# Kernel tuning notes

Measured on AMD Instinct MI355X. Metric: run time of the kernel, lower is better.

## Reference

```python
"""Two layers of a hybrid diffusion / flow-matching trunk (parallel gated branches:
bidirectional chunkwise retention, multi-head latent attention, Fourier channel-group
mixing; each branch SiLU-gated Mamba-style, merged by per-channel sigmoid gates, one
output projection, adaLN modulation, context as an un-noised prefix of the same trunk).

Inputs:
  x_prompt    (BATCH, SEQ, D_MODEL)            context tokens of new requests (group i)
  x_sample    (DEC_BATCH, DEC_SEQ, D_MODEL)    noisy latent tokens on a GRID_W-wide grid (group ii)
  cache_ckv   (DEC_BATCH, DEPTH, PAST_LEN, KV_LORA)   cached normalised MLA KV latents of the context
  cache_krope (DEC_BATCH, DEPTH, PAST_LEN, D_ROPE)    cached MLA decoupled rotary keys of the context (no position)
  state_ret   (DEC_BATCH, DEPTH, 2, H_RET, DK_RET, DV_RET)  final context retention states (fwd, bwd)
  c           (DEC_BATCH, D_MODEL)   conditioning vector of the denoising requests
  c_ctx       (D_MODEL,)             learned conditioning vector of context tokens
  followed by the per-layer weights (leading dim DEPTH) and the final norm gain.

Returns the tuple (y_prompt, y_sample, new_ckv, new_krope, new_ret):
  y_prompt  (BATCH, SEQ, D_MODEL)
  y_sample  (DEC_BATCH, DEC_SEQ, D_MODEL)
  new_ckv   (BATCH, DEPTH, SEQ, KV_LORA)
  new_krope (BATCH, DEPTH, SEQ, D_ROPE)
  new_ret   (BATCH, DEPTH, 2, H_RET, DK_RET, DV_RET)
"""
import jax, jax.numpy as jnp
from jax import lax
import numpy as np

D_MODEL = 1024
BATCH = 32
SEQ = 256
DEPTH = 2
DEC_BATCH = 4
DEC_SEQ = 1024
PAST_LEN = 512

GRID_W = 64
EPS = 1e-6
H_RET = 4
DK_RET = 64
DV_RET = 128
RET_W = H_RET * DV_RET
RET_CHUNK = 64
H_MLA = 8
Q_LORA = 384
KV_LORA = 256
D_NOPE = 64
D_ROPE = 32
D_VMLA = 64
MLA_W = H_MLA * D_VMLA
ROPE_BASE = 10000.0
Q_BLOCK = 128
F_GROUPS = 4
F_GROUP_W = 128
FOURIER_W = F_GROUPS * F_GROUP_W
N_BRANCH = 3
BRANCH_W = 512
SPLITS = [H_RET * DK_RET, H_RET * DK_RET, RET_W, RET_W,
          Q_LORA, KV_LORA, D_ROPE, MLA_W,
          FOURIER_W, FOURIER_W,
          N_BRANCH * D_MODEL]
IN_W = 256 + 256 + 512 + 512 + 384 + 256 + 32 + 512 + 512 + 512 + 3 * D_MODEL


def rms_norm(x, g):
    xf = x.astype(jnp.float32)
    y = xf * lax.rsqrt(jnp.mean(xf * xf, axis=-1, keepdims=True) + EPS)
    return (y * g.astype(jnp.float32)).astype(x.dtype)


def head_norm(o):
    of = o.astype(jnp.float32)
    mu = jnp.mean(of, axis=-1, keepdims=True)
    var = jnp.mean((of - mu) ** 2, axis=-1, keepdims=True)
    return ((of - mu) * lax.rsqrt(var + EPS)).astype(o.dtype)


def axial_rope(x):
    T = x.shape[1]
    rows = T // GRID_W
    row = jnp.repeat(jnp.arange(rows), GRID_W)
    col = jnp.tile(jnp.arange(GRID_W), rows)
    half = D_ROPE // 2
    nfreq = half // 2
    inv = ROPE_BASE ** (-jnp.arange(nfreq, dtype=jnp.float32) / nfreq)

    def rot(xa, pos):
        ang = pos.astype(jnp.float32)[:, None] * inv[None, :]
        cos = jnp.cos(ang)[None, :, None, :]
        sin = jnp.sin(ang)[None, :, None, :]
        x1, x2 = xa[..., :nfreq], xa[..., nfreq:]
        return jnp.concatenate([x1 * cos - x2 * sin, x1 * sin + x2 * cos], axis=-1)

    xf = x.astype(jnp.float32)
    out = jnp.concatenate([rot(xf[..., :half], row), rot(xf[..., half:], col)], axis=-1)
    return out.astype(x.dtype)


def retention_dir(q, k, v, log_gamma, s0):
    B, T, H, dk = q.shape
    dv = v.shape[-1]
    C = RET_CHUNK
    n = T // C
    dt = q.dtype
    lg = log_gamma.astype(jnp.float32)
    i = jnp.arange(C, dtype=jnp.float32)
    diff = i[:, None] - i[None, :]
    dmask = jnp.where(diff[None] >= 0,
                      jnp.exp(jnp.maximum(diff, 0.0)[None] * lg[:, None, None]), 0.0).astype(dt)
    xi = jnp.exp((i[:, None] + 1.0) * lg[None, :]).astype(dt)
    zeta = jnp.exp((C - 1.0 - i)[:, None] * lg[None, :]).astype(dt)
    chunk_decay = jnp.exp(C * lg).astype(dt)
    qc = q.reshape(B, n, C, H, dk)
    kc = k.reshape(B, n, C, H, dk)
    vc = v.reshape(B, n, C, H, dv)
    scores = jnp.einsum('bnihd,bnjhd->bnhij', qc, kc) * dmask[None, None]
    o_intra = jnp.einsum('bnhij,bnjhe->bnihe', scores, vc)
    kv = jnp.einsum('bnjhd,jh,bnjhe->nbhde', kc, zeta, vc)

    def step(s, kv_n):
        return s * chunk_decay[None, :, None, None] + kv_n, s

    s_final, s_before = lax.scan(step, s0.astype(dt), kv)
    o_cross = jnp.einsum('bnihd,nbhde->bnihe', qc, s_before) * xi[None, None, :, :, None]
    return (o_intra + o_cross).reshape(B, T, H, dv), s_final


def mla_attend(q_nope, q_rope, k_nope, k_rope, v):
    B, Tq, H, _ = q_nope.shape
    nb = Tq // Q_BLOCK
    scale = (D_NOPE + D_ROPE) ** -0.5

    def to_blocks(t):
        return t.reshape(B, nb, Q_BLOCK, H, t.shape[-1]).transpose(1, 0, 2, 3, 4)

    def block(qs):
        qn, qr = qs
        s = jnp.einsum('bqhd,bkhd->bhqk', qn, k_nope) + jnp.einsum('bqhd,bkd->bhqk', qr, k_rope)
        p = jax.nn.softmax(s.astype(jnp.float32) * scale, axis=-1).astype(v.dtype)
        return jnp.einsum('bhqk,bkhd->bqhd', p, v)

    o = lax.map(block, (to_blocks(q_nope), to_blocks(q_rope)))
    return o.transpose(1, 0, 2, 3, 4).reshape(B, Tq, H, v.shape[-1])


def fourier_mix(u):
    B, T, _ = u.shape
    ug = u.astype(jnp.float32).reshape(B, T, F_GROUPS, F_GROUP_W)
    f = jnp.fft.fft2(ug, axes=(1, 3)).real * ((T * F_GROUP_W) ** -0.5)
    return f.reshape(B, T, FOURIER_W).astype(u.dtype)


def layer(x, cvec, ctx, norm_g, w_mod, b_mod, w_in, ret_logit, q_norm_g, w_q_up,
          kv_norm_g, w_kv_up, w_branch, w_out):
    B, T, _ = x.shape
    mod = jax.nn.silu(cvec) @ w_mod + b_mod
    shift, scale, gate = jnp.split(mod[:, None, :], 3, axis=-1)
    h = rms_norm(x, norm_g) * (1 + scale) + shift
    split_at = np.cumsum(SPLITS)[:-1].tolist()
    rq, rk, rv, rz, q_lat, kv_lat, k_r, mz, fu, fz, gl = jnp.split(h @ w_in, split_at, axis=-1)

    rq = rq.reshape(B, T, H_RET, DK_RET)
    rk = rk.reshape(B, T, H_RET, DK_RET) * (DK_RET ** -0.5)
    rv = rv.reshape(B, T, H_RET, DV_RET)
    log_g = jax.nn.log_sigmoid(ret_logit.astype(jnp.float32))
    if ctx is None:
        s0f = jnp.zeros((B, H_RET, DK_RET, DV_RET), x.dtype)
        s0b = s0f
    else:
        ctx_ckv, ctx_kr, ctx_ret = ctx
        s0f, s0b = ctx_ret[:, 0], ctx_ret[:, 1]
    o_fw, s_f = retention_dir(rq, rk, rv, log_g[0], s0f)
    o_bw, s_b = retention_dir(rq[:, ::-1], rk[:, ::-1], rv[:, ::-1], log_g[1], s0b)
    o_r = head_norm(o_fw + o_bw[:, ::-1]).reshape(B, T, RET_W)

    q = (rms_norm(q_lat, q_norm_g) @ w_q_up).reshape(B, T, H_MLA, D_NOPE + D_ROPE)
    q_nope, q_rope = q[..., :D_NOPE], q[..., D_NOPE:]
    ckv = rms_norm(kv_lat, kv_norm_g)
    if ctx is None:
        keys_ckv, keys_kr = ckv, k_r
    else:
        q_rope = axial_rope(q_rope)
        keys_ckv = jnp.concatenate([ctx_ckv.astype(ckv.dtype), ckv], axis=1)
        keys_kr = jnp.concatenate([ctx_kr.astype(k_r.dtype),
                                   axial_rope(k_r[:, :, None, :])[:, :, 0]], axis=1)
    kv = (keys_ckv @ w_kv_up).reshape(B, -1, H_MLA, D_NOPE + D_VMLA)
    o_m = mla_attend(q_nope, q_rope, kv[..., :D_NOPE], keys_kr, kv[..., D_NOPE:]).reshape(B, T, MLA_W)

    o_f = fourier_mix(fu)

    branches = jnp.stack([o_r * jax.nn.silu(rz), o_m * jax.nn.silu(mz), o_f * jax.nn.silu(fz)], axis=2)
    proj = jnp.einsum('btnw,nwd->btnd', branches, w_branch)
    merged = jnp.sum(proj * jax.nn.sigmoid(gl.reshape(B, T, N_BRANCH, D_MODEL)), axis=2)
    x = x + gate * (merged @ w_out)
    new = (ckv, k_r, jnp.stack([s_f, s_b], axis=1)) if ctx is None else None
    return x, new


def setup_inputs(seed: int = 0) -> dict:
    key = jax.random.key(seed)
    ks = jax.random.split(key, 20)
    f32 = jnp.float32
    nrm = lambda k, shape, s: jax.random.normal(k, shape, f32) * s
    gam = 1.0 - 2.0 ** (-5.0 - jnp.arange(H_RET, dtype=f32))
    logit = jnp.log(gam) - jnp.log1p(-gam)
    return {
        "x_prompt": nrm(ks[0], (BATCH, SEQ, D_MODEL), 1.0),
        "x_sample": nrm(ks[1], (DEC_BATCH, DEC_SEQ, D_MODEL), 1.0),
        "cache_ckv": nrm(ks[2], (DEC_BATCH, DEPTH, PAST_LEN, KV_LORA), 1.0),
        "cache_krope": nrm(ks[3], (DEC_BATCH, DEPTH, PAST_LEN, D_ROPE), 1.0),
        "state_ret": nrm(ks[4], (DEC_BATCH, DEPTH, 2, H_RET, DK_RET, DV_RET), 0.5),
        "c": nrm(ks[5], (DEC_BATCH, D_MODEL), 1.0),
        "c_ctx": nrm(ks[6], (D_MODEL,), 1.0),
        "norm_g": 1.0 + nrm(ks[7], (DEPTH, D_MODEL), 0.02),
        "w_mod": nrm(ks[8], (DEPTH, D_MODEL, 3 * D_MODEL), 0.3 * D_MODEL ** -0.5),
        "b_mod": nrm(ks[9], (DEPTH, 3 * D_MODEL), 0.01),
        "w_in": nrm(ks[10], (DEPTH, D_MODEL, IN_W), D_MODEL ** -0.5),
        "ret_decay_logit": logit[None, None, :] + nrm(ks[11], (DEPTH, 2, H_RET), 0.05),
        "q_norm_g": 1.0 + nrm(ks[12], (DEPTH, Q_LORA), 0.02),
        "w_q_up": nrm(ks[13], (DEPTH, Q_LORA, H_MLA * (D_NOPE + D_ROPE)), Q_LORA ** -0.5),
        "kv_norm_g": 1.0 + nrm(ks[14], (DEPTH, KV_LORA), 0.02),
        "w_kv_up": nrm(ks[15], (DEPTH, KV_LORA, H_MLA * (D_NOPE + D_VMLA)), KV_LORA ** -0.5),
        "w_branch": nrm(ks[16], (DEPTH, N_BRANCH, BRANCH_W, D_MODEL), BRANCH_W ** -0.5),
        "w_out": nrm(ks[17], (DEPTH, D_MODEL, D_MODEL), D_MODEL ** -0.5),
        "final_norm_g": 1.0 + nrm(ks[18], (D_MODEL,), 0.02),
    }


def reference(x_prompt, x_sample, cache_ckv, cache_krope, state_ret, c, c_ctx, norm_g, w_mod,
              b_mod, w_in, ret_decay_logit, q_norm_g, w_q_up, kv_norm_g, w_kv_up, w_branch,
              w_out, final_norm_g):
    h = x_prompt
    ckvs, krs, rets = [], [], []
    for l in range(DEPTH):
        h, (ckv, kr, st) = layer(h, c_ctx[None, :], None, norm_g[l], w_mod[l], b_mod[l], w_in[l],
                                 ret_decay_logit[l], q_norm_g[l], w_q_up[l], kv_norm_g[l],
                                 w_kv_up[l], w_branch[l], w_out[l])
        ckvs.append(ckv)
        krs.append(kr)
        rets.append(st)
    y_prompt = rms_norm(h, final_norm_g)
    new_ckv = jnp.stack(ckvs, axis=1)
    new_krope = jnp.stack(krs, axis=1)
    new_ret = jnp.stack(rets, axis=1)

    z = x_sample
    for l in range(DEPTH):
        ctx = (cache_ckv[:, l], cache_krope[:, l], state_ret[:, l])
        z, _ = layer(z, c, ctx, norm_g[l], w_mod[l], b_mod[l], w_in[l], ret_decay_logit[l],
                     q_norm_g[l], w_q_up[l], kv_norm_g[l], w_kv_up[l], w_branch[l], w_out[l])
    y_sample = rms_norm(z, final_norm_g)
    return (y_prompt, y_sample, new_ckv, new_krope, new_ret)
```

## Files before the change

### kernel.hip

```cpp
#include <hip/hip_runtime.h>
#include <hip/hip_cooperative_groups.h>
#include <stdint.h>
#include <stdio.h>
namespace cg = cooperative_groups;

#ifndef ONE_LAUNCH
#define ONE_LAUNCH 1
#endif

typedef unsigned short bf16_t;
typedef short bf16x8 __attribute__((ext_vector_type(8)));
typedef float f32x4 __attribute__((ext_vector_type(4)));
typedef unsigned u32x4 __attribute__((ext_vector_type(4)));
typedef unsigned u32x2 __attribute__((ext_vector_type(2)));

constexpr int NTOK = 12288, NPR = 8192, NKEY = 14336;
constexpr float EPSN = 1e-6f;

constexpr size_t O_WIN   = 0;
constexpr size_t O_WQ    = O_WIN   + (size_t)2 * 6912 * 1024 * 2;
constexpr size_t O_WKV   = O_WQ    + (size_t)2 * 768 * 384 * 2;
constexpr size_t O_WBR   = O_WKV   + (size_t)2 * 1024 * 256 * 2;
constexpr size_t O_WO    = O_WBR   + (size_t)6 * 1024 * 512 * 2;
constexpr size_t O_CS    = O_WO    + (size_t)2 * 1024 * 1024 * 2;
constexpr size_t O_D256  = O_CS    + (size_t)256 * 128 * 2;
constexpr size_t O_D1024 = O_D256  + (size_t)256 * 512 * 2;
constexpr size_t O_S0T   = O_D1024 + (size_t)1024 * 2048 * 2;
constexpr size_t O_MOD   = O_S0T   + (size_t)64 * 128 * 64 * 2;
constexpr size_t O_H     = O_MOD   + (size_t)2 * 5 * 3072 * 4;
constexpr size_t O_UT    = O_H     + (size_t)NTOK * 1024 * 2;
constexpr size_t O_RQ    = O_UT    + (size_t)NTOK * 1024 * 2;
constexpr size_t O_RK    = O_RQ    + (size_t)NTOK * 256 * 2;
constexpr size_t O_RKT   = O_RK    + (size_t)NTOK * 256 * 2;
constexpr size_t O_RVT   = O_RKT   + (size_t)NPR * 256 * 2;
constexpr size_t O_KVLAT = O_RVT   + (size_t)NTOK * 512 * 2;
constexpr size_t O_KR    = O_KVLAT + (size_t)NTOK * 256 * 4;
constexpr size_t O_R2END = O_KR    + (size_t)NTOK * 32 * 4;
constexpr size_t O_VT    = O_RQ;
static_assert(O_VT + (size_t)NKEY * 512 * 2 <= O_R2END, "alias overflow");
constexpr size_t O_RZ    = O_R2END;
constexpr size_t O_MZ    = O_RZ    + (size_t)NTOK * 512 * 2;
constexpr size_t O_FZ    = O_MZ    + (size_t)NTOK * 512 * 2;
constexpr size_t O_FU    = O_FZ    + (size_t)NTOK * 512 * 2;
constexpr size_t O_QLAT  = O_FU    + (size_t)NTOK * 512 * 2;
constexpr size_t O_CKVA  = O_QLAT  + (size_t)NTOK * 384 * 2;
constexpr size_t O_KB    = O_CKVA  + (size_t)NKEY * 256 * 2;
constexpr size_t O_KRA   = O_KB    + (size_t)NKEY * 512 * 2;
constexpr size_t O_QB    = O_KRA   + (size_t)NKEY * 32 * 2;
constexpr size_t O_END   = O_QB    + (size_t)NTOK * 768 * 2;
constexpr size_t O_ROPE  = (O_END + 255) & ~(size_t)255;
constexpr size_t O_BAR   = O_ROPE + 4096;
static_assert(O_BAR + 16384 <= (size_t)256 * 1024 * 1024, "workspace too large");

constexpr size_t OUT_CKV = (size_t)NTOK * 1024;
constexpr size_t OUT_KR  = OUT_CKV + (size_t)32 * 2 * 256 * 256;
constexpr size_t OUT_RET = OUT_KR + (size_t)32 * 2 * 256 * 32;

struct Params {
  const float *x_prompt, *x_sample, *cache_ckv, *cache_krope, *state_ret, *c, *c_ctx, *norm_g, *w_mod, *b_mod,
      *w_in, *ret_logit, *q_norm_g, *w_q_up, *kv_norm_g, *w_kv_up, *w_branch, *w_out, *final_g;
  float* out;
  char* ws;
};

constexpr int PANEL = 128 * 64;
constexpr int ABYTES = 2 * PANEL;
constexpr int STAGE = 2 * ABYTES;
constexpr int LDS_GEMM = 2 * STAGE;
constexpr int LDS_TOTAL = LDS_GEMM;
static_assert(LDS_TOTAL <= 65536, "static LDS");

typedef float f32x2 __attribute__((ext_vector_type(2)));
typedef __bf16 bf16x2v __attribute__((ext_vector_type(2)));
__device__ __forceinline__ unsigned pk2(float lo, float hi) { const f32x2 v = {lo, hi}; return __builtin_bit_cast(unsigned, __builtin_convertvector(v, bf16x2v)); }
__device__ __forceinline__ bf16_t tobf(float x) { return (bf16_t)(pk2(x, 0.f) & 0xffffu); }
__device__ __forceinline__ float bflo(unsigned u) { return __uint_as_float(u << 16); }
__device__ __forceinline__ float bfhi(unsigned u) { return __uint_as_float(u & 0xffff0000u); }
__device__ __forceinline__ float ex2(float x) { return __builtin_amdgcn_exp2f(x); }
__device__ __forceinline__ float silu_f(float x) { return x / (1.f + __expf(-x)); }
__device__ __forceinline__ float sigm_f(float x) { return 1.f / (1.f + __expf(-x)); }
__device__ __forceinline__ u32x2 pk4(f32x4 v) { u32x2 r; r.x = pk2(v[0], v[1]); r.y = pk2(v[2], v[3]); return r; }
#define GAS __attribute__((address_space(1)))
#define LAS __attribute__((address_space(3)))
__device__ __forceinline__ u32x4 ldg16(const void* p) { return *(const GAS u32x4*)p; }
__device__ __forceinline__ int tidx() { int t = threadIdx.x; asm volatile("" : "+v"(t)); return t; }
__device__ __forceinline__ char* wsp(const char* w) { unsigned long long v = (unsigned long long)w; asm volatile("" : "+s"(v)); return (char*)v; }
__device__ __forceinline__ int swz(int r) { return (0 - ((r >> 2) & 3)) & 3; }
__device__ __forceinline__ float wave_sum(float v) {
#pragma unroll
  for (int o = 1; o < 64; o <<= 1) v += __shfl_xor(v, o);
  return v;
}
__device__ __forceinline__ f32x4 mfma16(bf16x8 a, bf16x8 b, f32x4 c) { return __builtin_amdgcn_mfma_f32_16x16x32_bf16(a, b, c, 0, 0, 0); }
__device__ __forceinline__ bf16x8 as_bf8(u32x4 v) { return __builtin_bit_cast(bf16x8, v); }

__device__ __forceinline__ void zero_acc(f32x4 (&acc)[4][4]) {
#pragma unroll
  for (int i = 0; i < 4; ++i)
#pragma unroll
    for (int j = 0; j < 4; ++j) acc[i][j] = (f32x4){0.f, 0.f, 0.f, 0.f};
}

template <bool SWAP, int NJ = 4, int PIPE = 1>
__device__ __forceinline__ void gemm_core(const bf16_t* __restrict__ A, int lda, const bf16_t* __restrict__ B, int ldb, int K,
                                          f32x4 (&acc)[4][NJ], char* lds, int& par, bool primed,
                                          const bf16_t* nA, int nlda, const bf16_t* nB, int nldb) {
  const int tid = tidx(), lane = tid & 63, wm = (tid >> 6) >> 1, wn = (tid >> 6) & 1;
  const int wid = __builtin_amdgcn_readfirstlane(tid >> 6);
  const int fr = lane & 15, fq = lane >> 4;
  const int fa = (wm * 64 + fr) * 64 + ((fq ^ swz(fr)) << 4);
  const int fb = ABYTES + (wn * NJ * 16 + fr) * 64 + ((fq ^ swz(fr)) << 4);
  const int lrow = lane >> 2, lchunk = (lane & 3) ^ swz(lrow);
  constexpr int NBL = NJ / 2;
  const GAS char* gA = (const GAS char*)(A + (size_t)(wid * 32 + lrow) * lda + lchunk * 8);
  const GAS char* gB = (const GAS char*)(B + (size_t)(wid * NBL * 16 + lrow) * ldb + lchunk * 8);
  const size_t a16 = (size_t)16 * lda * 2, b16 = (size_t)16 * ldb * 2;
  LAS char* ldsA = (LAS char*)lds + wid * 2048;
  LAS char* ldsB = (LAS char*)lds + ABYTES + wid * NBL * 1024;
  const int nk = K >> 6;
#define GC_ISSUE(pa, pb, sa, sb, stage, kbyte) do { \
    _Pragma("unroll") for (int g = 0; g < 2; ++g) _Pragma("unroll") for (int pn = 0; pn < 2; ++pn) \
      __builtin_amdgcn_global_load_lds((const GAS unsigned*)((pa) + g * (sa) + (kbyte) + pn * 64), (LAS unsigned*)(ldsA + (stage) + pn * PANEL + g * 1024), 16, 0, 0); \
    _Pragma("unroll") for (int g = 0; g < NBL; ++g) _Pragma("unroll") for (int pn = 0; pn < 2; ++pn) \
      __builtin_amdgcn_global_load_lds((const GAS unsigned*)((pb) + g * (sb) + (kbyte) + pn * 64), (LAS unsigned*)(ldsB + (stage) + pn * PANEL + g * 1024), 16, 0, 0); \
  } while (0)
  if (!primed) {
    GC_ISSUE(gA, gB, a16, b16, par * STAGE, 0);
    asm volatile("s_waitcnt vmcnt(0)" ::: "memory");
    __syncthreads();
  }
  for (int kt = 0; kt < nk; ++kt) {
    char* cur = lds + par * STAGE;
    if (kt + 1 < nk) GC_ISSUE(gA, gB, a16, b16, (par ^ 1) * STAGE, (size_t)(kt + 1) * 128);
    else if (nA) {
      const GAS char* hA = (const GAS char*)(nA + (size_t)(wid * 32 + lrow) * nlda + lchunk * 8);
      const GAS char* hB = (const GAS char*)(nB + (size_t)(wid * NBL * 16 + lrow) * nldb + lchunk * 8);
      GC_ISSUE(hA, hB, (size_t)16 * nlda * 2, (size_t)16 * nldb * 2, (par ^ 1) * STAGE, 0);
    }
    __builtin_amdgcn_sched_barrier(0);
    if (PIPE == 2) {
      bf16x8 af[2][4], bfr[NJ];
#pragma unroll
      for (int i = 0; i < 4; ++i) af[0][i] = *(const bf16x8*)(cur + fa + i * 1024);
#pragma unroll
      for (int j = 0; j < NJ; ++j) bfr[j] = *(const bf16x8*)(cur + fb + j * 1024);
#pragma unroll
      for (int i = 0; i < 4; ++i) af[1][i] = *(const bf16x8*)(cur + PANEL + fa + i * 1024);
      __builtin_amdgcn_sched_barrier(0);
#pragma unroll
      for (int i = 0; i < 4; ++i)
#pragma unroll
        for (int j = 0; j < NJ; ++j) acc[i][j] = SWAP ? mfma16(bfr[j], af[0][i], acc[i][j]) : mfma16(af[0][i], bfr[j], acc[i][j]);
#pragma unroll
      for (int j = 0; j < NJ; ++j) bfr[j] = *(const bf16x8*)(cur + PANEL + fb + j * 1024);
#pragma unroll
      for (int i = 0; i < 4; ++i)
#pragma unroll
        for (int j = 0; j < NJ; ++j) acc[i][j] = SWAP ? mfma16(bfr[j], af[1][i], acc[i][j]) : mfma16(af[1][i], bfr[j], acc[i][j]);
    } else if (PIPE == 1) {
      bf16x8 af[2][4], bfr[2][NJ];
#pragma unroll
      for (int ks = 0; ks < 2; ++ks) {
#pragma unroll
        for (int i = 0; i < 4; ++i) af[ks][i] = *(const bf16x8*)(cur + ks * PANEL + fa + i * 1024);
#pragma unroll
        for (int j = 0; j < NJ; ++j) bfr[ks][j] = *(const bf16x8*)(cur + ks * PANEL + fb + j * 1024);
      }
      __builtin_amdgcn_sched_barrier(0);
#pragma unroll
      for (int ks = 0; ks < 2; ++ks)
#pragma unroll
        for (int i = 0; i < 4; ++i)
#pragma unroll
          for (int j = 0; j < NJ; ++j) acc[i][j] = SWAP ? mfma16(bfr[ks][j], af[ks][i], acc[i][j]) : mfma16(af[ks][i], bfr[ks][j], acc[i][j]);
    } else {
#pragma unroll
      for (int ks = 0; ks < 2; ++ks) {
        bf16x8 af[4], bfr[NJ];
#pragma unroll
        for (int i = 0; i < 4; ++i) af[i] = *(const bf16x8*)(cur + ks * PANEL + fa + i * 1024);
#pragma unroll
        for (int j = 0; j < NJ; ++j) bfr[j] = *(const bf16x8*)(cur + ks * PANEL + fb + j * 1024);
#pragma unroll
        for (int i = 0; i < 4; ++i)
#pragma unroll
          for (int j = 0; j < NJ; ++j) acc[i][j] = SWAP ? mfma16(bfr[j], af[i], acc[i][j]) : mfma16(af[i], bfr[j], acc[i][j]);
      }
    }
    __builtin_amdgcn_sched_barrier(0);
    asm volatile("s_waitcnt vmcnt(0)" ::: "memory");
    __syncthreads();
    par ^= 1;
  }
#undef GC_ISSUE
}
template <bool SWAP, int NJ = 4>
__device__ __forceinline__ void gemm_core(const bf16_t* __restrict__ A, int lda, const bf16_t* __restrict__ B, int ldb, int K,
                                          f32x4 (&acc)[4][NJ], char* lds) {
  int par = 0;
  gemm_core<SWAP, NJ>(A, lda, B, ldb, K, acc, lds, par, false, nullptr, 0, nullptr, 0);
}

__device__ __forceinline__ void tr_tile(const float* __restrict__ src, int lds_, int k0, int ns0, bf16_t* __restrict__ dst, int ldd, int nd0,
                                        const float* __restrict__ ksc, char* lds) {
  bf16_t* T = (bf16_t*)lds;
  const int tid = tidx();
  __syncthreads();
#pragma unroll
  for (int i = 0; i < 2; ++i) {
    const int kk = (tid >> 3) + 32 * i, nn4 = (tid & 7) * 4;
    const f32x4 v = *(const f32x4*)(src + (size_t)(k0 + kk) * lds_ + ns0 + nn4);
    const float s = ksc ? ksc[k0 + kk] : 1.f;
#pragma unroll
    for (int e = 0; e < 4; ++e) T[(nn4 + e) * 72 + kk] = tobf(v[e] * s);
  }
  __syncthreads();
  const int nn = tid >> 3, kc = (tid & 7) * 8;
  const u32x4 w = *(const u32x4*)(T + nn * 72 + kc);
  *(u32x4*)(dst + (size_t)(nd0 + nn) * ldd + k0 + kc) = w;
}

__device__ __forceinline__ void tr_tile2(const float* __restrict__ src, int lds_, int k0, int ns0, bf16_t* __restrict__ dst, int ldd, int nd0,
                                         const float* __restrict__ ksc, char* lds) {
  bf16_t* T = (bf16_t*)lds;
  const int tid = tidx();
  __syncthreads();
  f32x4 v[4];
#pragma unroll
  for (int i = 0; i < 4; ++i) v[i] = *(const GAS f32x4*)(src + (size_t)(k0 + (tid >> 3) + 32 * i) * lds_ + ns0 + (tid & 7) * 4);
#pragma unroll
  for (int i = 0; i < 4; ++i) {
    const int kk = (tid >> 3) + 32 * i, nn4 = (tid & 7) * 4;
    const float sc = ksc ? ksc[k0 + kk] : 1.f;
#pragma unroll
    for (int e = 0; e < 4; ++e) T[(nn4 + e) * 136 + kk] = tobf(v[i][e] * sc);
  }
  __syncthreads();
  const int nn = tid >> 3, kc = (tid & 7) * 16;
  const u32x4 w0 = *(const u32x4*)(T + nn * 136 + kc), w1 = *(const u32x4*)(T + nn * 136 + kc + 8);
  bf16_t* d = dst + (size_t)(nd0 + nn) * ldd + k0 + kc;
  *(u32x4*)d = w0; *(u32x4*)(d + 8) = w1;
}

constexpr int P0_GEMV = 192, P0_WIN = 3408, P0_WQ = 144, P0_WKV = 128, P0_WBR = 768, P0_WO = 512, P0_S0 = 256, P0_PAD = 96, P0_TAB = 1105;
constexpr int P0_N = P0_GEMV + P0_WIN + P0_WQ + P0_WKV + P0_WBR + P0_WO + P0_S0 + P0_PAD + P0_TAB;

__device__ __forceinline__ void phase0_item(const Params& p, int j, char* lds) {
  const int tid = tidx();
  char* ws = wsp(p.ws);
  if (j < P0_GEMV) {
    const int l = j / 96, cgi = j % 96;
    float* sv = (float*)lds;
    float* red = (float*)(lds + 20480);
    __syncthreads();
    for (int i = tid; i < 5120; i += 256) { const int v = i >> 10, k = i & 1023; const float x = (v == 0) ? p.c_ctx[k] : p.c[(v - 1) * 1024 + k]; sv[i] = silu_f(x); }
    __syncthreads();
    const int c4 = tid & 7, kg = tid >> 3;
    const float* w = p.w_mod + (size_t)l * 1024 * 3072 + cgi * 32 + c4 * 4;
    f32x4 a0 = {0.f, 0.f, 0.f, 0.f}, a1 = a0, a2 = a0, a3 = a0, a4 = a0;
#pragma unroll 8
    for (int k = kg * 32; k < kg * 32 + 32; ++k) {
      const f32x4 wv = *(const GAS f32x4*)(w + (size_t)k * 3072);
      a0 += wv * sv[k]; a1 += wv * sv[1024 + k]; a2 += wv * sv[2048 + k]; a3 += wv * sv[3072 + k]; a4 += wv * sv[4096 + k];
    }
    *(f32x4*)(red + (kg * 5 + 0) * 32 + c4 * 4) = a0; *(f32x4*)(red + (kg * 5 + 1) * 32 + c4 * 4) = a1; *(f32x4*)(red + (kg * 5 + 2) * 32 + c4 * 4) = a2;
    *(f32x4*)(red + (kg * 5 + 3) * 32 + c4 * 4) = a3; *(f32x4*)(red + (kg * 5 + 4) * 32 + c4 * 4) = a4;
    __syncthreads();
    if (tid < 160) {
      const int v = tid >> 5, c2 = tid & 31;
      float sm = p.b_mod[l * 3072 + cgi * 32 + c2];
#pragma unroll 8
      for (int g = 0; g < 32; ++g) sm += red[(g * 5 + v) * 32 + c2];
      ((float*)(ws + O_MOD))[(l * 5 + v) * 3072 + cgi * 32 + c2] = sm;
    }
    return;
  }
  j -= P0_GEMV;
  if (j < P0_WIN) {
    const int l = j / 1704, r = j % 1704, kt = r / 213, nt = r % 213, c0 = nt * 32;
    const int nd0 = c0 < 2176 ? c0 : (c0 < 2208 ? 3712 + (c0 - 2176) : (c0 < 3744 ? c0 - 32 : c0 + 96));
    tr_tile2(p.w_in + (size_t)l * 1024 * 6816, 6816, kt * 128, c0, (bf16_t*)(ws + O_WIN) + (size_t)l * 6912 * 1024, 1024, nd0, nullptr, lds);
    return;
  }
  j -= P0_WIN;
  if (j < P0_WQ) {
    const int l = j / 72, r = j % 72, kt = r / 24, nt = r % 24;
    tr_tile2(p.w_q_up + (size_t)l * 384 * 768, 768, kt * 128, nt * 32, (bf16_t*)(ws + O_WQ) + (size_t)l * 768 * 384, 384, nt * 32, p.q_norm_g + l * 384, lds);
    return;
  }
  j -= P0_WQ;
  if (j < P0_WKV) {
    const int l = j / 64, r = j % 64, kt = r / 32, nt = r % 32, c0 = nt * 32, h = c0 >> 7, e = c0 & 127;
    const int nd0 = e < 64 ? h * 64 + e : 512 + h * 64 + (e - 64);
    tr_tile2(p.w_kv_up + (size_t)l * 256 * 1024, 1024, kt * 128, c0, (bf16_t*)(ws + O_WKV) + (size_t)l * 1024 * 256, 256, nd0, nullptr, lds);
    return;
  }
  j -= P0_WKV;
  if (j < P0_WBR) {
    const int mat = j / 128, r = j % 128, kt = r / 32, nt = r % 32;
    tr_tile2(p.w_branch + (size_t)mat * 512 * 1024, 1024, kt * 128, nt * 32, (bf16_t*)(ws + O_WBR) + (size_t)mat * 1024 * 512, 512, nt * 32, nullptr, lds);
    return;
  }
  j -= P0_WBR;
  if (j < P0_WO) {
    const int l = j / 256, r = j % 256, kt = r / 32, nt = r % 32;
    tr_tile2(p.w_out + (size_t)l * 1024 * 1024, 1024, kt * 128, nt * 32, (bf16_t*)(ws + O_WO) + (size_t)l * 1024 * 1024, 1024, nt * 32, nullptr, lds);
    return;
  }
  j -= P0_WO;
  if (j < P0_S0) {
    const int mat = j >> 2, nt = j & 3;
    tr_tile(p.state_ret + (size_t)mat * 64 * 128, 128, 0, nt * 32, (bf16_t*)(ws + O_S0T) + (size_t)mat * 128 * 64, 64, nt * 32, nullptr, lds);
    return;
  }
  j -= P0_S0;
  if (j < P0_PAD) {
    const int l = j / 48, r = j % 48;
    bf16_t* d = (bf16_t*)(ws + O_WIN) + ((size_t)l * 6912 + 3744) * 1024 + (size_t)r * 2048 + tid * 8;
    *(u32x4*)d = (u32x4){0u, 0u, 0u, 0u};
    return;
  }
  j -= P0_PAD;
  {
    float v[8];
    bf16_t* dst;
    if (j == 1104) {
      float* rt = (float*)(ws + O_ROPE);
#pragma unroll
      for (int q = 0; q < 2; ++q) {
        const int idx = tid * 2 + q, pos = idx >> 3, f = idx & 7;
        const float ang = (float)pos * exp2f(-(float)f * 1.66096404744f);
        rt[idx * 2] = cosf(ang); rt[idx * 2 + 1] = sinf(ang);
      }
      return;
// ... 2 lines not shown
      const int e0 = j * 2048 + tid * 8; dst = (bf16_t*)(ws + O_CS) + e0;
      const int n = e0 >> 7, k = e0 & 127;
#pragma unroll
      for (int e = 0; e < 8; ++e) {
        const float fr = (float)(((n & 127) * (k + e)) & 127) * (1.f / 128.f);
        v[e] = (n < 128) ? __builtin_amdgcn_cosf(fr) : __builtin_amdgcn_sinf(fr);
      }
    } else if (j < 80) {
      const int e0 = (j - 16) * 2048 + tid * 8; dst = (bf16_t*)(ws + O_D256) + e0;
      const int k1 = e0 >> 9, kk = e0 & 511;
#pragma unroll
      for (int e = 0; e < 8; ++e) {
        const int t = (kk + e) & 255;
        const float fr = (float)((k1 * t) & 255) * (1.f / 256.f);
        v[e] = (kk < 256) ? __builtin_amdgcn_cosf(fr) : -__builtin_amdgcn_sinf(fr);
      }
    } else {
      const int e0 = (j - 80) * 2048 + tid * 8; dst = (bf16_t*)(ws + O_D1024) + e0;
      const int k1 = e0 >> 11, kk = e0 & 2047;
#pragma unroll
      for (int e = 0; e < 8; ++e) {
        const int t = (kk + e) & 1023;
        const float fr = (float)((k1 * t) & 1023) * (1.f / 1024.f);
        v[e] = (kk < 1024) ? __builtin_amdgcn_cosf(fr) : -__builtin_amdgcn_sinf(fr);
      }
    }
    u32x4 w; w.x = pk2(v[0], v[1]); w.y = pk2(v[2], v[3]); w.z = pk2(v[4], v[5]); w.w = pk2(v[6], v[7]);
    *(u32x4*)dst = w;
  }
}

__device__ __forceinline__ void norm_item(const Params& p, int l, int item, const float* xp, const float* xs) {
  const int tid = tidx(), lane = tid & 63, wid = tid >> 6;
  bf16_t* H = (bf16_t*)(p.ws + O_H);
#pragma unroll 3
  for (int i = 0; i < 6; ++i) {
    const int row = item * 24 + wid * 6 + i;
    const float* src = row < NPR ? xp + (size_t)row * 1024 : xs + (size_t)(row - NPR) * 1024;
    const int v = row < NPR ? 0 : 1 + ((row - NPR) >> 10);
    const float* mod = (const float*)(p.ws + O_MOD) + (l * 5 + v) * 3072;
    f32x4 x[4]; float ss = 0.f;
#pragma unroll
    for (int q = 0; q < 4; ++q) { x[q] = *(const f32x4*)(src + (q * 64 + lane) * 4); ss += x[q][0] * x[q][0] + x[q][1] * x[q][1] + x[q][2] * x[q][2] + x[q][3] * x[q][3]; }
    ss = wave_sum(ss);
    const float rstd = rsqrtf(ss * (1.f / 1024.f) + EPSN);
#pragma unroll
    for (int q = 0; q < 4; ++q) {
      const int col = (q * 64 + lane) * 4;
      const f32x4 g = *(const f32x4*)(p.norm_g + l * 1024 + col), sc = *(const f32x4*)(mod + 1024 + col), sh = *(const f32x4*)(mod + col);
      f32x4 h;
#pragma unroll
      for (int e = 0; e < 4; ++e) h[e] = x[q][e] * rstd * g[e] * (1.f + sc[e]) + sh[e];
      *(u32x2*)(H + (size_t)row * 1024 + col) = pk4(h);
    }
  }
}
__device__ __forceinline__ void final_item(const Params& p, int item) {
  const int tid = tidx(), lane = tid & 63, wid = tid >> 6;
#pragma unroll 3
  for (int i = 0; i < 6; ++i) {
    const int row = item * 24 + wid * 6 + i;
    float* src = p.out + (size_t)row * 1024;
    f32x4 x[4]; float ss = 0.f;
#pragma unroll
    for (int q = 0; q < 4; ++q) { x[q] = *(const f32x4*)(src + (q * 64 + lane) * 4); ss += x[q][0] * x[q][0] + x[q][1] * x[q][1] + x[q][2] * x[q][2] + x[q][3] * x[q][3]; }
    ss = wave_sum(ss);
    const float rstd = rsqrtf(ss * (1.f / 1024.f) + EPSN);
#pragma unroll
    for (int q = 0; q < 4; ++q) {
      const int col = (q * 64 + lane) * 4;
      const f32x4 g = *(const f32x4*)(p.final_g + col);
      f32x4 y;
#pragma unroll
      for (int e = 0; e < 4; ++e) y[e] = x[q][e] * rstd * g[e];
      *(f32x4*)(src + col) = y;
    }
  }
}

__device__ __forceinline__ void s2_tile(const Params& p, int l, int tile, char* lds) {
  const int tid = tidx(), lane = tid & 63, wid = tid >> 6, wm = wid >> 1, wn = wid & 1, fr = lane & 15, fq = lane >> 4;
  const int m = (tile / 480) * 16 + (tile % 16), nt = (tile % 480) / 16, m0 = m * 128, n0 = nt * 128;
  char* ws = wsp(p.ws);
  const bf16_t* A = (const bf16_t*)(ws + O_H) + (size_t)m0 * 1024;
  const bf16_t* B = (const bf16_t*)(ws + O_WIN) + ((size_t)l * 6912 + n0) * 1024;
  f32x4 acc[4][4];
  zero_acc(acc);
  if (nt >= 4 && nt < 8) {
    gemm_core<false>(A, 1024, B, 1024, 1024, acc, lds);
    bf16_t* RVT = (bf16_t*)(ws + O_RVT);
#pragma unroll
    for (int i = 0; i < 4; ++i) {
      const int tok = m0 + wm * 64 + i * 16 + fq * 4;
      size_t base; int T, b, t;
      if (tok < NPR) { b = tok >> 8; t = tok & 255; T = 256; base = 0; } else { const int s = tok - NPR; b = s >> 10; t = s & 1023; T = 1024; base = (size_t)NPR * 512; }
#pragma unroll
      for (int j = 0; j < 4; ++j) {
        const int c = n0 - 512 + wn * 64 + j * 16 + fr, h = c >> 7, vd = c & 127;
        *(u32x2*)(RVT + base + ((size_t)(b * 4 + h) * 128 + vd) * T + t) = pk4(acc[i][j]);
      }
    }
    return;
  }
  gemm_core<true>(A, 1024, B, 1024, 1024, acc, lds);
  bf16_t* dst = nullptr; int ld = 0, c0 = 0, op = 0;
  if (nt < 2) { dst = (bf16_t*)(ws + O_RQ); ld = 256; c0 = 0; }
// ... 428 lines not shown
#pragma unroll
      for (int j = 0; j < 4; ++j) {
        const int c = n0 - 512 + wn * 64 + j * 16 + fr, h = c >> 6, vd = c & 63;
        *(u32x2*)(VT + base + ((size_t)(b * 8 + h) * 64 + vd) * Tk + k) = pk4(acc[i][j]);
      }
    }
  }
}

template <int NJ>
__device__ __forceinline__ void f2_tile(const Params& p, int tile, char* lds) {
  const int tid = tidx(), lane = tid & 63, wid = tid >> 6, wm = wid >> 1, wn = wid & 1, fr = lane & 15, fq = lane >> 4;
  char* ws = wsp(p.ws);
  const bf16_t *A, *B; int K, tokb, g, nh = 0; float scale;
  if (NJ == 2) {
    const int b = tile >> 6, mt = (tile >> 1) & 7; g = (tile >> 4) & 3; nh = tile & 1;
    A = (const bf16_t*)(ws + O_D1024) + (size_t)mt * 128 * 2048; K = 2048;
    B = (const bf16_t*)(ws + O_UT) + (size_t)NPR * 1024 + ((size_t)(b * 4 + g) * 128 + nh * 64) * 2048;
    tokb = NPR + b * 1024 + mt * 128; scale = 0.00276213586400995f;
  } else {
    const int b = tile >> 3, mt = tile & 1; g = (tile >> 1) & 3;
    A = (const bf16_t*)(ws + O_D256) + (size_t)mt * 128 * 512; K = 512;
    B = (const bf16_t*)(ws + O_UT) + (size_t)(b * 4 + g) * 128 * 512;
    tokb = b * 256 + mt * 128; scale = 0.0055242717280199f;
  }
  f32x4 acc[4][NJ];
#pragma unroll
  for (int i = 0; i < 4; ++i)
#pragma unroll
    for (int j = 0; j < NJ; ++j) acc[i][j] = (f32x4){0.f, 0.f, 0.f, 0.f};
  gemm_core<true, NJ>(A, K, B, K, K, acc, lds);
  bf16_t* FZ = (bf16_t*)(ws + O_FZ);
#pragma unroll
  for (int i = 0; i < 4; ++i) {
    const int tok = tokb + wm * 64 + i * 16 + fr;
#pragma unroll
    for (int j = 0; j < NJ; ++j) {
      bf16_t* gp = FZ + (size_t)tok * 512 + g * 128 + nh * 64 + wn * (NJ * 16) + j * 16 + fq * 4;
      const u32x2 gz = *(const u32x2*)gp;
      f32x4 y;
      y[0] = acc[i][j][0] * scale * bflo(gz.x); y[1] = acc[i][j][1] * scale * bfhi(gz.x);
      y[2] = acc[i][j][2] * scale * bflo(gz.y); y[3] = acc[i][j][3] * scale * bfhi(gz.y);
      *(u32x2*)gp = pk4(y);
    }
  }
}

template <int NJ>
__device__ __forceinline__ void s6_tile(const Params& p, int l, int tile, int ntile, char* lds, int& par, bool& primed) {
  const int tid = tidx(), lane = tid & 63, wid = tid >> 6, wm = wid >> 1, wn = wid & 1, fr = lane & 15, fq = lane >> 4;
  constexpr int NT = 32 / NJ, BN = NJ * 32;
  const int m = (tile / (32 * NT)) * 32 + (tile % 32), nt = (tile % (32 * NT)) / 32, m0 = m * 128, n0 = nt * BN;
  char* ws = wsp(p.ws);
  const bf16_t* Hh = (const bf16_t*)(ws + O_H);
  const bf16_t* Wg = (const bf16_t*)(ws + O_WIN) + ((size_t)l * 6912 + 3840) * 1024;
  const bf16_t* Wb = (const bf16_t*)(ws + O_WBR) + (size_t)(l * 3) * 1024 * 512;
  f32x4 tot[4][NJ], acc[4][NJ];
  u32x2 sg[4][NJ];
#pragma unroll
  for (int i = 0; i < 4; ++i)
#pragma unroll
    for (int j = 0; j < NJ; ++j) tot[i][j] = (f32x4){0.f, 0.f, 0.f, 0.f};
#pragma unroll 1
  for (int nb = 0; nb < 3; ++nb) {
#pragma unroll
    for (int i = 0; i < 4; ++i)
#pragma unroll
      for (int j = 0; j < NJ; ++j) acc[i][j] = (f32x4){0.f, 0.f, 0.f, 0.f};
    const size_t boff = nb == 0 ? O_RZ : (nb == 1 ? O_MZ : O_FZ);
    const bf16_t* brA = (const bf16_t*)(ws + boff) + (size_t)m0 * 512;
    const bf16_t* brB = Wb + ((size_t)nb * 1024 + n0) * 512;
    gemm_core<true, NJ, 2>(Hh + (size_t)m0 * 1024, 1024, Wg + ((size_t)nb * 1024 + n0) * 1024, 1024, 1024, acc, lds, par, primed, brA, 512, brB, 512);
#pragma unroll
    for (int i = 0; i < 4; ++i)
#pragma unroll
      for (int j = 0; j < NJ; ++j) { f32x4 sv;
#pragma unroll
        for (int e = 0; e < 4; ++e) sv[e] = fmaxf(sigm_f(acc[i][j][e]), 1e-6f);
        sg[i][j] = pk4(sv);
        tot[i][j][0] *= __builtin_amdgcn_rcpf(bflo(sg[i][j].x)); tot[i][j][1] *= __builtin_amdgcn_rcpf(bfhi(sg[i][j].x));
        tot[i][j][2] *= __builtin_amdgcn_rcpf(bflo(sg[i][j].y)); tot[i][j][3] *= __builtin_amdgcn_rcpf(bfhi(sg[i][j].y)); }
    const bf16_t *nA = nullptr, *nB = nullptr;
    if (nb < 2) { nA = Hh + (size_t)m0 * 1024; nB = Wg + ((size_t)(nb + 1) * 1024 + n0) * 1024; }
    else if (ntile >= 0) { nA = Hh + (size_t)(((ntile / (32 * NT)) * 32 + (ntile % 32)) * 128) * 1024; nB = Wg + (size_t)(((ntile % (32 * NT)) / 32) * BN) * 1024; }
    gemm_core<true, NJ, 2>(brA, 512, brB, 512, 512, tot, lds, par, true, nA, 1024, nB, 1024);
    primed = nA != nullptr;
#pragma unroll
    for (int i = 0; i < 4; ++i)
#pragma unroll
      for (int j = 0; j < NJ; ++j) {
        tot[i][j][0] *= bflo(sg[i][j].x); tot[i][j][1] *= bfhi(sg[i][j].x);
        tot[i][j][2] *= bflo(sg[i][j].y); tot[i][j][3] *= bfhi(sg[i][j].y);
      }
  }
  bf16_t* MG = (bf16_t*)(ws + O_UT);
#pragma unroll
  for (int i = 0; i < 4; ++i) {
    const int tok = m0 + wm * 64 + i * 16 + fr;
#pragma unroll
    for (int j = 0; j < NJ; ++j) *(u32x2*)(MG + (size_t)tok * 1024 + n0 + wn * (NJ * 16) + j * 16 + fq * 4) = pk4(tot[i][j]);
  }
}

__device__ __forceinline__ void s7_tile(const Params& p, int l, int tile, const float* xp, const float* xs, char* lds) {
  const int tid = tidx(), lane = tid & 63, wid = tid >> 6, wm = wid >> 1, wn = wid & 1, fr = lane & 15, fq = lane >> 4;
  const int m = (tile / 512) * 32 + (tile % 32), nt = (tile % 512) / 32, m0 = m * 128, n0 = nt * 64;
  char* ws = wsp(p.ws);
  f32x4 acc[4][2];
#pragma unroll
  for (int i = 0; i < 4; ++i) { acc[i][0] = (f32x4){0.f, 0.f, 0.f, 0.f}; acc[i][1] = (f32x4){0.f, 0.f, 0.f, 0.f}; }
  gemm_core<true, 2>((const bf16_t*)(ws + O_UT) + (size_t)m0 * 1024, 1024, (const bf16_t*)(ws + O_WO) + ((size_t)l * 1024 + n0) * 1024, 1024, 1024, acc, lds);
#pragma unroll
  for (int i = 0; i < 4; ++i) {
    const int tok = m0 + wm * 64 + i * 16 + fr;
    const float* src = tok < NPR ? xp + (size_t)tok * 1024 : xs + (size_t)(tok - NPR) * 1024;
    const int v = tok < NPR ? 0 : 1 + ((tok - NPR) >> 10);
    const float* gate = (const float*)(ws + O_MOD) + (l * 5 + v) * 3072 + 2048;
#pragma unroll
    for (int j = 0; j < 2; ++j) {
      const int col = n0 + wn * 32 + j * 16 + fq * 4;
      const f32x4 x = *(const f32x4*)(src + col), gt = *(const f32x4*)(gate + col);
      f32x4 y;
#pragma unroll
      for (int e = 0; e < 4; ++e) y[e] = x[e] + gt[e] * acc[i][j][e];
      *(f32x4*)(p.out + (size_t)tok * 1024 + col) = y;
    }
  }
}

constexpr int NPHASE = 16;
__device__ __forceinline__ int q_issue(unsigned* ctr) {
  int v = 0;
  if (threadIdx.x == 0) v = (int)__hip_atomic_fetch_add(ctr, 1u, __ATOMIC_RELAXED, __HIP_MEMORY_SCOPE_AGENT);
  return v;
}
__device__ __forceinline__ int q_bcast(int v, char* lds) {
  __syncthreads();
  if (threadIdx.x == 0) *(volatile int*)lds = v;
  __syncthreads();
  const int it = *(volatile int*)lds;
  __syncthreads();
  return it;
}
__device__ __forceinline__ void run_phase(const Params& p, int ph, char* lds, unsigned* qctr) {
  const int bid = blockIdx.x, nb = gridDim.x;
// ... 132 lines not shown
```

Baseline: 1.251 ms.

## Run gate projection GEMM in FP8 with scaled MFMA and 8-bit gate storage

Adds FP8 copies of the normalised hidden state and of the gate-projection weight columns (weights pre-scaled by 32), produced alongside the existing bf16 writes. The s6 gate GEMM now uses the 16x16x128 FP8 scaled MFMA over these byte operands, halving the bytes loaded for that GEMM and using the higher-throughput FP8 path. Sigmoid gates are quantised to 8-bit integers in registers and the running total is held in bf16 between branches, reducing register pressure. This trades precision in the gate GEMM and gate values for throughput, and adds extra stores during the norm and weight-transpose stages.

```diff
diff --git a/kernel.hip b/kernel.hip
--- a/kernel.hip
+++ b/kernel.hip
@@ -47,7 +47,9 @@
 constexpr size_t O_KB    = O_CKVA  + (size_t)NKEY * 256 * 2;
 constexpr size_t O_KRA   = O_KB    + (size_t)NKEY * 512 * 2;
 constexpr size_t O_QB    = O_KRA   + (size_t)NKEY * 32 * 2;
-constexpr size_t O_END   = O_QB    + (size_t)NTOK * 768 * 2;
+constexpr size_t O_H8    = O_QB    + (size_t)NTOK * 768 * 2;
+constexpr size_t O_WG8   = O_H8    + (size_t)NTOK * 1024;
+constexpr size_t O_END   = O_WG8   + (size_t)2 * 3072 * 1024;
 constexpr size_t O_ROPE  = (O_END + 255) & ~(size_t)255;
 constexpr size_t O_BAR   = O_ROPE + 4096;
 static_assert(O_BAR + 16384 <= (size_t)256 * 1024 * 1024, "workspace too large");
@@ -74,6 +76,8 @@
 typedef __bf16 bf16x2v __attribute__((ext_vector_type(2)));
 __device__ __forceinline__ unsigned pk2(float lo, float hi) { const f32x2 v = {lo, hi}; return __builtin_bit_cast(unsigned, __builtin_convertvector(v, bf16x2v)); }
 __device__ __forceinline__ bf16_t tobf(float x) { return (bf16_t)(pk2(x, 0.f) & 0xffffu); }
+typedef int v8i __attribute__((ext_vector_type(8)));
+__device__ __forceinline__ unsigned pk4f8(float a, float b, float c, float d) { unsigned w = 0; w = __builtin_amdgcn_cvt_pk_fp8_f32(a, b, w, false); w = __builtin_amdgcn_cvt_pk_fp8_f32(c, d, w, true); return w; }
 __device__ __forceinline__ float bflo(unsigned u) { return __uint_as_float(u << 16); }
 __device__ __forceinline__ float bfhi(unsigned u) { return __uint_as_float(u & 0xffff0000u); }
 __device__ __forceinline__ float ex2(float x) { return __builtin_amdgcn_exp2f(x); }
@@ -101,10 +105,10 @@
     for (int j = 0; j < 4; ++j) acc[i][j] = (f32x4){0.f, 0.f, 0.f, 0.f};
 }
 
-template <bool SWAP, int NJ = 4, int PIPE = 1>
-__device__ __forceinline__ void gemm_core(const bf16_t* __restrict__ A, int lda, const bf16_t* __restrict__ B, int ldb, int K,
-                                          f32x4 (&acc)[4][NJ], char* lds, int& par, bool primed,
-                                          const bf16_t* nA, int nlda, const bf16_t* nB, int nldb) {
+template <bool SWAP, int NJ, int PIPE, bool F8>
+__device__ __forceinline__ void gemm_bytes(const char* __restrict__ A, int lda, const char* __restrict__ B, int ldb, int Kb,
+                                           f32x4 (&acc)[4][NJ], char* lds, int& par, bool primed,
+                                           const char* nA, int nlda, const char* nB, int nldb) {
   const int tid = tidx(), lane = tid & 63, wm = (tid >> 6) >> 1, wn = (tid >> 6) & 1;
   const int wid = __builtin_amdgcn_readfirstlane(tid >> 6);
   const int fr = lane & 15, fq = lane >> 4;
@@ -112,12 +116,12 @@
   const int fb = ABYTES + (wn * NJ * 16 + fr) * 64 + ((fq ^ swz(fr)) << 4);
   const int lrow = lane >> 2, lchunk = (lane & 3) ^ swz(lrow);
   constexpr int NBL = NJ / 2;
-  const GAS char* gA = (const GAS char*)(A + (size_t)(wid * 32 + lrow) * lda + lchunk * 8);
-  const GAS char* gB = (const GAS char*)(B + (size_t)(wid * NBL * 16 + lrow) * ldb + lchunk * 8);
-  const size_t a16 = (size_t)16 * lda * 2, b16 = (size_t)16 * ldb * 2;
+  const GAS char* gA = (const GAS char*)(A + (size_t)(wid * 32 + lrow) * lda + lchunk * 16);
+  const GAS char* gB = (const GAS char*)(B + (size_t)(wid * NBL * 16 + lrow) * ldb + lchunk * 16);
+  const size_t a16 = (size_t)16 * lda, b16 = (size_t)16 * ldb;
   LAS char* ldsA = (LAS char*)lds + wid * 2048;
   LAS char* ldsB = (LAS char*)lds + ABYTES + wid * NBL * 1024;
-  const int nk = K >> 6;
+  const int nk = Kb >> 7;
 #define GC_ISSUE(pa, pb, sa, sb, stage, kbyte) do { \
     _Pragma("unroll") for (int g = 0; g < 2; ++g) _Pragma("unroll") for (int pn = 0; pn < 2; ++pn) \
       __builtin_amdgcn_global_load_lds((const GAS unsigned*)((pa) + g * (sa) + (kbyte) + pn * 64), (LAS unsigned*)(ldsA + (stage) + pn * PANEL + g * 1024), 16, 0, 0); \
@@ -133,12 +137,31 @@
     char* cur = lds + par * STAGE;
     if (kt + 1 < nk) GC_ISSUE(gA, gB, a16, b16, (par ^ 1) * STAGE, (size_t)(kt + 1) * 128);
     else if (nA) {
-      const GAS char* hA = (const GAS char*)(nA + (size_t)(wid * 32 + lrow) * nlda + lchunk * 8);
-      const GAS char* hB = (const GAS char*)(nB + (size_t)(wid * NBL * 16 + lrow) * nldb + lchunk * 8);
-      GC_ISSUE(hA, hB, (size_t)16 * nlda * 2, (size_t)16 * nldb * 2, (par ^ 1) * STAGE, 0);
+      const GAS char* hA = (const GAS char*)(nA + (size_t)(wid * 32 + lrow) * nlda + lchunk * 16);
+      const GAS char* hB = (const GAS char*)(nB + (size_t)(wid * NBL * 16 + lrow) * nldb + lchunk * 16);
+      GC_ISSUE(hA, hB, (size_t)16 * nlda, (size_t)16 * nldb, (par ^ 1) * STAGE, 0);
     }
     __builtin_amdgcn_sched_barrier(0);
-    if (PIPE == 2) {
+    if (F8) {
+#pragma unroll
+      for (int ih = 0; ih < 2; ++ih) {
+        v8i av[2];
+#pragma unroll
+        for (int ii = 0; ii < 2; ++ii) {
+          const u32x4 a0 = *(const u32x4*)(cur + fa + (ih * 2 + ii) * 1024), a1 = *(const u32x4*)(cur + PANEL + fa + (ih * 2 + ii) * 1024);
+          av[ii] = (v8i){(int)a0.x, (int)a0.y, (int)a0.z, (int)a0.w, (int)a1.x, (int)a1.y, (int)a1.z, (int)a1.w};
+        }
+#pragma unroll
+        for (int j = 0; j < NJ; ++j) {
+          const u32x4 b0 = *(const u32x4*)(cur + fb + j * 1024), b1 = *(const u32x4*)(cur + PANEL + fb + j * 1024);
+          const v8i bv = {(int)b0.x, (int)b0.y, (int)b0.z, (int)b0.w, (int)b1.x, (int)b1.y, (int)b1.z, (int)b1.w};
+#pragma unroll
+          for (int ii = 0; ii < 2; ++ii)
+            acc[ih * 2 + ii][j] = SWAP ? __builtin_amdgcn_mfma_scale_f32_16x16x128_f8f6f4(bv, av[ii], acc[ih * 2 + ii][j], 0, 0, 0, 0x7f7f7f7f, 0, 0x7f7f7f7f)
+                                       : __builtin_amdgcn_mfma_scale_f32_16x16x128_f8f6f4(av[ii], bv, acc[ih * 2 + ii][j], 0, 0, 0, 0x7f7f7f7f, 0, 0x7f7f7f7f);
+        }
+      }
+    } else if (PIPE == 2) {
       bf16x8 af[2][4], bfr[NJ];
 #pragma unroll
       for (int i = 0; i < 4; ++i) af[0][i] = *(const bf16x8*)(cur + fa + i * 1024);
@@ -193,6 +216,12 @@
     par ^= 1;
   }
 #undef GC_ISSUE
+}
+template <bool SWAP, int NJ = 4, int PIPE = 1>
+__device__ __forceinline__ void gemm_core(const bf16_t* __restrict__ A, int lda, const bf16_t* __restrict__ B, int ldb, int K,
+                                          f32x4 (&acc)[4][NJ], char* lds, int& par, bool primed,
+                                          const bf16_t* nA, int nlda, const bf16_t* nB, int nldb) {
+  gemm_bytes<SWAP, NJ, PIPE, false>((const char*)A, lda * 2, (const char*)B, ldb * 2, K * 2, acc, lds, par, primed, (const char*)nA, nlda * 2, (const char*)nB, nldb * 2);
 }
 template <bool SWAP, int NJ = 4>
 __device__ __forceinline__ void gemm_core(const bf16_t* __restrict__ A, int lda, const bf16_t* __restrict__ B, int ldb, int K,
@@ -221,8 +250,9 @@
 }
 
 __device__ __forceinline__ void tr_tile2(const float* __restrict__ src, int lds_, int k0, int ns0, bf16_t* __restrict__ dst, int ldd, int nd0,
-                                         const float* __restrict__ ksc, char* lds) {
+                                         const float* __restrict__ ksc, char* lds, unsigned char* dst8 = nullptr) {
   bf16_t* T = (bf16_t*)lds;
+  unsigned char* T8 = (unsigned char*)lds + 8704;
   const int tid = tidx();
   __syncthreads();
   f32x4 v[4];
@@ -234,9 +264,14 @@
     const float sc = ksc ? ksc[k0 + kk] : 1.f;
 #pragma unroll
     for (int e = 0; e < 4; ++e) T[(nn4 + e) * 136 + kk] = tobf(v[i][e] * sc);
+    if (dst8) {
+#pragma unroll
+      for (int e = 0; e < 4; ++e) T8[(nn4 + e) * 144 + kk] = (unsigned char)(__builtin_amdgcn_cvt_pk_fp8_f32(v[i][e] * 32.f, 0.f, 0, false) & 0xff);
+    }
   }
   __syncthreads();
   const int nn = tid >> 3, kc = (tid & 7) * 16;
+  if (dst8) *(u32x4*)(dst8 + (size_t)nn * 1024 + k0 + kc) = *(const u32x4*)(T8 + nn * 144 + kc);
   const u32x4 w0 = *(const u32x4*)(T + nn * 136 + kc), w1 = *(const u32x4*)(T + nn * 136 + kc + 8);
   bf16_t* d = dst + (size_t)(nd0 + nn) * ldd + k0 + kc;
   *(u32x4*)d = w0; *(u32x4*)(d + 8) = w1;
@@ -279,7 +314,8 @@
   if (j < P0_WIN) {
     const int l = j / 1704, r = j % 1704, kt = r / 213, nt = r % 213, c0 = nt * 32;
     const int nd0 = c0 < 2176 ? c0 : (c0 < 2208 ? 3712 + (c0 - 2176) : (c0 < 3744 ? c0 - 32 : c0 + 96));
-    tr_tile2(p.w_in + (size_t)l * 1024 * 6816, 6816, kt * 128, c0, (bf16_t*)(ws + O_WIN) + (size_t)l * 6912 * 1024, 1024, nd0, nullptr, lds);
+    tr_tile2(p.w_in + (size_t)l * 1024 * 6816, 6816, kt * 128, c0, (bf16_t*)(ws + O_WIN) + (size_t)l * 6912 * 1024, 1024, nd0, nullptr, lds,
+             nd0 >= 3840 ? (unsigned char*)(ws + O_WG8) + ((size_t)l * 3072 + (nd0 - 3840)) * 1024 : nullptr);
     return;
   }
   j -= P0_WIN;
@@ -388,6 +424,7 @@
 #pragma unroll
       for (int e = 0; e < 4; ++e) h[e] = x[q][e] * rstd * g[e] * (1.f + sc[e]) + sh[e];
       *(u32x2*)(H + (size_t)row * 1024 + col) = pk4(h);
+      *(unsigned*)(p.ws + O_H8 + (size_t)row * 1024 + col) = pk4f8(h[0], h[1], h[2], h[3]);
     }
   }
 }
@@ -922,45 +959,50 @@
   constexpr int NT = 32 / NJ, BN = NJ * 32;
   const int m = (tile / (32 * NT)) * 32 + (tile % 32), nt = (tile % (32 * NT)) / 32, m0 = m * 128, n0 = nt * BN;
   char* ws = wsp(p.ws);
-  const bf16_t* Hh = (const bf16_t*)(ws + O_H);
-  const bf16_t* Wg = (const bf16_t*)(ws + O_WIN) + ((size_t)l * 6912 + 3840) * 1024;
+  const char* H8 = (const char*)(ws + O_H8);
+  const char* W8 = (const char*)(ws + O_WG8) + (size_t)l * 3072 * 1024;
   const bf16_t* Wb = (const bf16_t*)(ws + O_WBR) + (size_t)(l * 3) * 1024 * 512;
   f32x4 tot[4][NJ], acc[4][NJ];
-  u32x2 sg[4][NJ];
+  unsigned sg[4][NJ];
 #pragma unroll
   for (int i = 0; i < 4; ++i)
 #pragma unroll
     for (int j = 0; j < NJ; ++j) tot[i][j] = (f32x4){0.f, 0.f, 0.f, 0.f};
 #pragma unroll 1
   for (int nb = 0; nb < 3; ++nb) {
+    u32x2 totp[4][NJ];
 #pragma unroll
     for (int i = 0; i < 4; ++i)
 #pragma unroll
-      for (int j = 0; j < NJ; ++j) acc[i][j] = (f32x4){0.f, 0.f, 0.f, 0.f};
+      for (int j = 0; j < NJ; ++j) { totp[i][j] = pk4(tot[i][j]); acc[i][j] = (f32x4){0.f, 0.f, 0.f, 0.f}; }
     const size_t boff = nb == 0 ? O_RZ : (nb == 1 ? O_MZ : O_FZ);
     const bf16_t* brA = (const bf16_t*)(ws + boff) + (size_t)m0 * 512;
     const bf16_t* brB = Wb + ((size_t)nb * 1024 + n0) * 512;
-    gemm_core<true, NJ, 2>(Hh + (size_t)m0 * 1024, 1024, Wg + ((size_t)nb * 1024 + n0) * 1024, 1024, 1024, acc, lds, par, primed, brA, 512, brB, 512);
+    gemm_bytes<true, NJ, 2, true>(H8 + (size_t)m0 * 1024, 1024, W8 + ((size_t)nb * 1024 + n0) * 1024, 1024, 1024, acc, lds, par, primed, (const char*)brA, 1024, (const char*)brB, 1024);
 #pragma unroll
     for (int i = 0; i < 4; ++i)
 #pragma unroll
-      for (int j = 0; j < NJ; ++j) { f32x4 sv;
-#pragma unroll
-        for (int e = 0; e < 4; ++e) sv[e] = fmaxf(sigm_f(acc[i][j][e]), 1e-6f);
-        sg[i][j] = pk4(sv);
-        tot[i][j][0] *= __builtin_amdgcn_rcpf(bflo(sg[i][j].x)); tot[i][j][1] *= __builtin_amdgcn_rcpf(bfhi(sg[i][j].x));
-        tot[i][j][2] *= __builtin_amdgcn_rcpf(bflo(sg[i][j].y)); tot[i][j][3] *= __builtin_amdgcn_rcpf(bfhi(sg[i][j].y)); }
-    const bf16_t *nA = nullptr, *nB = nullptr;
-    if (nb < 2) { nA = Hh + (size_t)m0 * 1024; nB = Wg + ((size_t)(nb + 1) * 1024 + n0) * 1024; }
-    else if (ntile >= 0) { nA = Hh + (size_t)(((ntile / (32 * NT)) * 32 + (ntile % 32)) * 128) * 1024; nB = Wg + (size_t)(((ntile % (32 * NT)) / 32) * BN) * 1024; }
-    gemm_core<true, NJ, 2>(brA, 512, brB, 512, 512, tot, lds, par, true, nA, 1024, nB, 1024);
+      for (int j = 0; j < NJ; ++j) {
+        unsigned q = 0;
+#pragma unroll
+        for (int e = 0; e < 4; ++e) {
+          const unsigned qe = (unsigned)fmaxf(sigm_f(acc[i][j][e] * 0.03125f) * 255.f + 0.5f, 1.f);
+          q |= qe << (8 * e);
+          tot[i][j][e] = (e == 0 ? bflo(totp[i][j].x) : e == 1 ? bfhi(totp[i][j].x) : e == 2 ? bflo(totp[i][j].y) : bfhi(totp[i][j].y)) * __builtin_amdgcn_rcpf((float)qe * (1.f / 255.f));
+        }
+        sg[i][j] = q;
+      }
+    const char *nA = nullptr, *nB = nullptr;
+    if (nb < 2) { nA = H8 + (size_t)m0 * 1024; nB = W8 + ((size_t)(nb + 1) * 1024 + n0) * 1024; }
+    else if (ntile >= 0) { nA = H8 + (size_t)(((ntile / (32 * NT)) * 32 + (ntile % 32)) * 128) * 1024; nB = W8 + (size_t)(((ntile % (32 * NT)) / 32) * BN) * 1024; }
+    gemm_bytes<true, NJ, 2, false>((const char*)brA, 1024, (const char*)brB, 1024, 1024, tot, lds, par, true, nA, 1024, nB, 1024);
     primed = nA != nullptr;
 #pragma unroll
     for (int i = 0; i < 4; ++i)
 #pragma unroll
       for (int j = 0; j < NJ; ++j) {
-        tot[i][j][0] *= bflo(sg[i][j].x); tot[i][j][1] *= bfhi(sg[i][j].x);
-        tot[i][j][2] *= bflo(sg[i][j].y); tot[i][j][3] *= bfhi(sg[i][j].y);
+        tot[i][j][0] *= (float)(sg[i][j] & 0xffu) * (1.f / 255.f); tot[i][j][1] *= (float)((sg[i][j] >> 8) & 0xffu) * (1.f / 255.f);
+        tot[i][j][2] *= (float)((sg[i][j] >> 16) & 0xffu) * (1.f / 255.f); tot[i][j][3] *= (float)(sg[i][j] >> 24) * (1.f / 255.f);
       }
   }
   bf16_t* MG = (bf16_t*)(ws + O_UT);
```

Result: faster. 1.195 ms (-4.5%).
